# Kernel optimization log

Measured on AMD Instinct MI355X. Metric: run time of the kernel, lower is better.

Reference implementation:

```python
"""Hybrid decoder trunk: DEPTH post-norm (DeepNorm) layers, each a single mixer sub-layer with
parallel head groups: forgetting attention (FoX), chunkwise retention (RetNet) and stick-breaking
attention, all reading the same residual-stream input through one combined input projection,
each branch gated by SiLU(gate), concatenated over head groups into one output projection.

Inputs:
  x           (BATCH, SEQ, D_MODEL)
  w_in        (DEPTH, D_MODEL, 4*D_MIX + N_FOX_HEADS)   columns: [q | k | v | gate | forget-gate logits]
  b_fgate     (DEPTH, N_FOX_HEADS)
  ret_gn_gain (DEPTH, D_RET)
  w_out       (DEPTH, D_MIX, D_MODEL)
  ln_gain     (DEPTH, D_MODEL)
  ln_bias     (DEPTH, D_MODEL)
Output: (BATCH, SEQ, D_MODEL)
"""
import jax, jax.numpy as jnp
from jax import lax

D_MODEL = 1024
BATCH = 16
SEQ = 2048
DEPTH = 2

HEAD_DIM = 64
N_FOX_HEADS = 6
N_RET_HEADS = 6
N_SB_HEADS = 4
N_HEADS = N_FOX_HEADS + N_RET_HEADS + N_SB_HEADS
D_MIX = N_HEADS * HEAD_DIM
D_RET = N_RET_HEADS * HEAD_DIM
Q_BLOCK = 128
RET_CHUNK = 128
ROPE_BASE = 10000.0
LN_EPS = 1e-5
GN_EPS = 1e-5
DEEPNORM_ALPHA = (2 * DEPTH) ** 0.25
DEEPNORM_BETA = (8 * DEPTH) ** -0.25
FGATE_BIAS_MEAN = 3.0


def _layernorm(x, gain, bias):
    xf = x.astype(jnp.float32)
    mu = jnp.mean(xf, axis=-1, keepdims=True)
    var = jnp.mean(jnp.square(xf - mu), axis=-1, keepdims=True)
    return ((xf - mu) * lax.rsqrt(var + LN_EPS) * gain + bias).astype(x.dtype)


def _rotary(t, pos):
    half = t.shape[-1] // 2
    inv_freq = 1.0 / (ROPE_BASE ** (jnp.arange(half, dtype=jnp.float32) / half))
    ang = pos[:, None] * inv_freq[None, :]
    cos, sin = jnp.cos(ang), jnp.sin(ang)
    t1, t2 = t[..., :half], t[..., half:]
    return jnp.concatenate([t1 * cos - t2 * sin, t1 * sin + t2 * cos], axis=-1)


def _to_blocks(t, n_blocks, block):
    B, H = t.shape[0], t.shape[1]
    t = t.reshape((B, H, n_blocks, block) + t.shape[3:])
    return jnp.moveaxis(t, 2, 0)


def _from_blocks(o):
    nb, B, H, blk, d = o.shape
    return o.transpose(1, 0, 3, 2, 4).reshape(B, nb * blk, H * d)


def _fox_attention(q, k, v, c):
    B, H, S, d = q.shape
    nb = S // Q_BLOCK
    scale = d ** -0.5
    k_pos = jnp.arange(S)

    def block(args):
        qi, ci, i = args
        q_pos = i * Q_BLOCK + jnp.arange(Q_BLOCK)
        s = jnp.einsum('bhqd,bhkd->bhqk', qi, k).astype(jnp.float32) * scale
        s = s + ci[..., None] - c[:, :, None, :]
        s = jnp.where(k_pos[None, :] <= q_pos[:, None], s, -jnp.inf)
        p = jax.nn.softmax(s, axis=-1)
        return jnp.einsum('bhqk,bhkd->bhqd', p.astype(v.dtype), v)

    o = lax.map(block, (_to_blocks(q, nb, Q_BLOCK), _to_blocks(c, nb, Q_BLOCK), jnp.arange(nb)))
    return _from_blocks(o)


def _stick_breaking(q, k, v):
    B, H, S, d = q.shape
    nb = S // Q_BLOCK
    scale = d ** -0.5
    k_pos = jnp.arange(S)

    def block(args):
        qi, i = args
        q_pos = i * Q_BLOCK + jnp.arange(Q_BLOCK)
        z = jnp.einsum('bhqd,bhkd->bhqk', qi, k).astype(jnp.float32) * scale
        strict = k_pos[None, :] < q_pos[:, None]
        log_rem = jnp.where(strict, jax.nn.log_sigmoid(-z), 0.0)
        tail = lax.cumsum(log_rem, axis=3, reverse=True) - log_rem
        log_a = jax.nn.log_sigmoid(z) + tail
        a = jnp.where(strict, jnp.exp(log_a), 0.0)
        return jnp.einsum('bhqk,bhkd->bhqd', a.astype(v.dtype), v)

    o = lax.map(block, (_to_blocks(q, nb, Q_BLOCK), jnp.arange(nb)))
    return _from_blocks(o)


def _retention(q, k, v, gn_gain):
    B, H, S, d = q.shape
    C = RET_CHUNK
    nc = S // C
    pos = jnp.arange(S, dtype=jnp.float32)
    q = _rotary(q, pos)
    k = _rotary(k, pos) * (d ** -0.5)
    log_g = jnp.log(1.0 - 2.0 ** (-5.0 - jnp.arange(H, dtype=jnp.float32)))
    idx = jnp.arange(C, dtype=jnp.float32)
    diff = idx[:, None] - idx[None, :]
    intra_decay = jnp.where(diff >= 0, jnp.exp(jnp.maximum(diff, 0.0)[None] * log_g[:, None, None]), 0.0)
    query_decay = jnp.exp((idx[None, :] + 1.0) * log_g[:, None])
    key_decay = jnp.exp((C - 1.0 - idx[None, :]) * log_g[:, None])
    chunk_decay = jnp.exp(C * log_g)

    def step(state, inp):
        qc, kc, vc = inp
        scores = jnp.einsum('bhnd,bhmd->bhnm', qc, kc) * intra_decay
        o = jnp.einsum('bhnm,bhmv->bhnv', scores, vc)
        o = o + jnp.einsum('bhnd,bhdv->bhnv', qc, state) * query_decay[:, :, None]
        new_state = chunk_decay[:, None, None] * state + jnp.einsum(
            'bhmd,bhmv->bhdv', kc * key_decay[:, :, None], vc)
        return new_state, o

    state0 = jnp.zeros((B, H, d, d), jnp.float32)
    _, o = lax.scan(step, state0, (_to_blocks(q, nc, C), _to_blocks(k, nc, C), _to_blocks(v, nc, C)))
    o = o.transpose(1, 0, 3, 2, 4)
    o = o.reshape(B, S, H, d)
    mu = jnp.mean(o, axis=-1, keepdims=True)
    var = jnp.mean(jnp.square(o - mu), axis=-1, keepdims=True)
    o = (o - mu) * lax.rsqrt(var + GN_EPS) * gn_gain.astype(jnp.float32).reshape(H, d)
    return o.reshape(B, S, H * d)


def _hybrid_layer(x, w_in, b_fgate, gn_gain, w_out, ln_gain, ln_bias):
    B, S, _ = x.shape
    proj = jnp.einsum('bsd,de->bse', x, w_in)
    q = proj[..., :D_MIX]
    k = proj[..., D_MIX:2 * D_MIX]
    v = proj[..., 2 * D_MIX:3 * D_MIX]
    gate = proj[..., 3 * D_MIX:4 * D_MIX]
    f_logit = (proj[..., 4 * D_MIX:] + b_fgate).astype(jnp.float32)

    def heads(t):
        return t.reshape(B, S, N_HEADS, HEAD_DIM).transpose(0, 2, 1, 3)

    q, k, v = heads(q), heads(k), heads(v)
    f0, f1 = 0, N_FOX_HEADS
    r0, r1 = N_FOX_HEADS, N_FOX_HEADS + N_RET_HEADS

    c = lax.cumsum(jax.nn.log_sigmoid(f_logit), axis=1).transpose(0, 2, 1)
    o_fox = _fox_attention(q[:, f0:f1], k[:, f0:f1], v[:, f0:f1], c)
    o_ret = _retention(q[:, r0:r1].astype(jnp.float32), k[:, r0:r1].astype(jnp.float32),
                       v[:, r0:r1].astype(jnp.float32), gn_gain).astype(x.dtype)
    o_sb = _stick_breaking(q[:, r1:], k[:, r1:], v[:, r1:])

    y = jnp.concatenate([o_fox.astype(x.dtype), o_ret, o_sb.astype(x.dtype)], axis=-1) * jax.nn.silu(gate)
    out = jnp.einsum('bse,ed->bsd', y, w_out)
    return _layernorm(DEEPNORM_ALPHA * x + out, ln_gain, ln_bias)


def setup_inputs(seed: int = 0) -> dict:
    key = jax.random.key(seed)
    ks = jax.random.split(key, 10)
    std_in = D_MODEL ** -0.5
    x = jax.random.normal(ks[0], (BATCH, SEQ, D_MODEL), jnp.float32)
    w_qk = jax.random.normal(ks[1], (DEPTH, D_MODEL, 2 * D_MIX), jnp.float32) * std_in
    w_v = jax.random.normal(ks[2], (DEPTH, D_MODEL, D_MIX), jnp.float32) * (std_in * DEEPNORM_BETA)
    w_g = jax.random.normal(ks[3], (DEPTH, D_MODEL, D_MIX), jnp.float32) * std_in
    w_f = jax.random.normal(ks[4], (DEPTH, D_MODEL, N_FOX_HEADS), jnp.float32) * std_in
    w_in = jnp.concatenate([w_qk, w_v, w_g, w_f], axis=-1)
    b_fgate = FGATE_BIAS_MEAN + jax.random.normal(ks[5], (DEPTH, N_FOX_HEADS), jnp.float32)
    ret_gn_gain = 1.0 + 0.02 * jax.random.normal(ks[6], (DEPTH, D_RET), jnp.float32)
    w_out = jax.random.normal(ks[7], (DEPTH, D_MIX, D_MODEL), jnp.float32) * (D_MIX ** -0.5 * DEEPNORM_BETA)
    ln_gain = 1.0 + 0.02 * jax.random.normal(ks[8], (DEPTH, D_MODEL), jnp.float32)
    ln_bias = 0.02 * jax.random.normal(ks[9], (DEPTH, D_MODEL), jnp.float32)
    return {'x': x, 'w_in': w_in, 'b_fgate': b_fgate, 'ret_gn_gain': ret_gn_gain,
            'w_out': w_out, 'ln_gain': ln_gain, 'ln_bias': ln_bias}


def reference(x, w_in, b_fgate, ret_gn_gain, w_out, ln_gain, ln_bias):
    for layer in range(DEPTH):
        x = _hybrid_layer(x, w_in[layer], b_fgate[layer], ret_gn_gain[layer],
                          w_out[layer], ln_gain[layer], ln_bias[layer])
    return x
```

## Files before the change

kernel.hip:

```cpp
#include <hip/hip_runtime.h>
#include <hip/hip_cooperative_groups.h>
#include <cstdio>
#include <cstdint>
#include <cmath>
namespace cg = cooperative_groups;
namespace pg8 {
#define PG8_LAS __attribute__((address_space(3)))
typedef unsigned short bf16_t;
typedef short bf16x8 __attribute__((ext_vector_type(8)));
typedef float f32x4 __attribute__((ext_vector_type(4)));
typedef unsigned u32x4 __attribute__((ext_vector_type(4)));
constexpr int BM = 256, BK = 64, HALF = 128, HTB = HALF * BK * 2  , STAGE_BYTES = 8 * HTB, NXCD = 8, WGM = 8;

__host__ __device__ __forceinline__ int lds_byte(int r, int c) { const int st = (r >> 4) * 2 + (c >> 5), rr = r & 15, cc = c & 31, ob = rr * 64 + cc * 2; return st * 1024 + (ob ^ (((ob >> 9) & 1) << 5)); }
__host__ __device__ __forceinline__ void stage_rc(int b, int& R, int& C) { const int st = b / 1024, sb = b % 1024, swz = sb ^ (((sb >> 9) & 1) << 5); R = (st >> 1) * 16 + swz / 64; C = (st & 1) * 32 + (swz % 64) / 2; }
__host__ __device__ __forceinline__ int perm32(int rho) { const int n = rho >> 4, i = rho & 15; return 8 * (i >> 2) + 4 * n + (i & 3); }

struct Unit { int pm, pn; };
struct Gemm { const bf16_t* A; const bf16_t* Bt; int M, N, K; };

struct StaticOrder {
    int nM, nN, nwg, G, c;
    __host__ __device__ void init(int M, int N, int G_, int c_) { nM = M / BM; nN = N / BM; nwg = nM * nN; G = G_; c = c_; }
    __host__ __device__ bool next(int i, Unit& u) const {
// ... 37 lines not shown
#pragma unroll
                for (int bj = 0; bj < 2; ++bj) { f32x4 v0 = acc[ai][bj][m][0] + bv[bj][0], v1 = acc[ai][bj][m][1] + bv[bj][1];
                    if (ACT == 1) { f32x2 a = gelu_pk((f32x2){v0[0], v0[1]}), b = gelu_pk((f32x2){v0[2], v0[3]}), c = gelu_pk((f32x2){v1[0], v1[1]}), d = gelu_pk((f32x2){v1[2], v1[3]});
                        v0 = (f32x4){a.x, a.y, b.x, b.y}; v1 = (f32x4){c.x, c.y, d.x, d.y}; }
                    v0 = v0 * sc; v1 = v1 * sc; u32x4 w; w.x = cvt_pk_bf16(v0[0], v0[1]); w.y = cvt_pk_bf16(v0[2], v0[3]); w.z = cvt_pk_bf16(v1[0], v1[1]); w.w = cvt_pk_bf16(v1[2], v1[3]);
                    *(u32x4*)(rowp + bj * HALF) = w; } }
    }
};
struct EpiResid {
    static constexpr bool PERM = true, AFTER_DRAIN = false;
    const float* res; float* out; int ldc; float alpha;
    __device__ __forceinline__ void operator()(const f32x4 (&acc)[2][2][4][2], const Unit& u, int wr, int wc, int fr, int fq) const {
        const int row0 = u.pm * BM + wr * 64 + fr; const int col0 = u.pn * BM + wc * 32 + 8 * fq;
#pragma unroll
        for (int ai = 0; ai < 2; ++ai)
#pragma unroll
            for (int m = 0; m < 4; ++m) { const size_t ro = (size_t)(row0 + ai * HALF + m * 16) * ldc + col0;
#pragma unroll
                for (int bj = 0; bj < 2; ++bj) {
                    const f32x4 r0 = *(const f32x4*)(res + ro + bj * HALF), r1 = *(const f32x4*)(res + ro + bj * HALF + 4);
                    const f32x4 v0 = acc[ai][bj][m][0] + r0 * alpha, v1 = acc[ai][bj][m][1] + r1 * alpha;
                    *(f32x4*)(out + ro + bj * HALF) = v0; *(f32x4*)(out + ro + bj * HALF + 4) = v1; } }
    }
};
struct EpiInProj {
    static constexpr bool PERM = true, AFTER_DRAIN = false;
    bf16_t* O; const float* rope;
    __device__ __forceinline__ void operator()(const f32x4 (&acc)[2][2][4][2], const Unit& u, int wr, int wc, int fr, int fq) const {
        const int row0 = u.pm * BM + wr * 64 + fr;
#pragma unroll
        for (int bj = 0; bj < 2; ++bj) {
            const int colg = u.pn * BM + bj * HALF + wc * 32, col0 = colg + 8 * fq, head = colg >> 6;
            const bool isrot = (head >= 6 && head < 12) || (head >= 22 && head < 28);
            const float sc = head >= 16 ? 0.125f : 1.f;
            const int i0 = ((colg & 63) + 8 * fq) >> 1;
#pragma unroll
            for (int ai = 0; ai < 2; ++ai)
#pragma unroll
                for (int m = 0; m < 4; ++m) {
                    const int row = row0 + ai * HALF + m * 16;
                    f32x4 v0 = acc[ai][bj][m][0], v1 = acc[ai][bj][m][1];
                    if (isrot) {
                        const int pos = row & 2047;
                        const f32x4 c = *(const f32x4*)(rope + pos * 32 + i0), s = *(const f32x4*)(rope + 2048 * 32 + pos * 32 + i0);
                        f32x4 w0, w1;
                        w0[0] = (v0[0] * c[0] - v0[1] * s[0]) * sc; w0[1] = (v0[0] * s[0] + v0[1] * c[0]) * sc;
                        w0[2] = (v0[2] * c[1] - v0[3] * s[1]) * sc; w0[3] = (v0[2] * s[1] + v0[3] * c[1]) * sc;
                        w1[0] = (v1[0] * c[2] - v1[1] * s[2]) * sc; w1[1] = (v1[0] * s[2] + v1[1] * c[2]) * sc;
                        w1[2] = (v1[2] * c[3] - v1[3] * s[3]) * sc; w1[3] = (v1[2] * s[3] + v1[3] * c[3]) * sc;
                        v0 = w0; v1 = w1;
                    }
                    u32x4 w; w.x = cvt_pk_bf16(v0[0], v0[1]); w.y = cvt_pk_bf16(v0[2], v0[3]); w.z = cvt_pk_bf16(v1[0], v1[1]); w.w = cvt_pk_bf16(v1[2], v1[3]);
                    *(u32x4*)(O + (size_t)row * 4096 + col0) = w;
                }
        }
    }
};
template <class Epi, class Sched, bool ALIGN_EPI = false, bool SP2 = false>
__device__ __forceinline__ void gemm_phase(PG8_LAS unsigned char* lds, const Gemm g, const Sched& S, const Epi& E) {
    int tid = threadIdx.x; asm volatile("" : "+v"(tid));
    const int wid = __builtin_amdgcn_readfirstlane(tid >> 6), lane = tid & 63, wr = wid >> 2, wc = wid & 3, fr = lane & 15, fq = lane >> 4;
    const int K = g.K, nt = K / BK;
    unsigned voffA[2], voffB[2];
#pragma unroll
    for (int i = 0; i < 2; ++i) { int R, C; stage_rc(tid * 16 + i * 8192, R, C); const int Rb = Epi::PERM ? ((R & ~31) + perm32(R & 31)) : R;
        voffA[i] = (unsigned)(R * K + C) * 2u; voffB[i] = (unsigned)(Rb * K + C) * 2u; }
    const size_t kstep = (size_t)(BK * 2);
    const size_t hstep = (size_t)HALF * K * 2;
    const size_t tstep = 2 * hstep;
    const unsigned ldsw = (unsigned)wid * 1024u;
    const int aoff = lds_byte(wr * 64 + fr, fq * 8), boff = lds_byte(wc * 32 + fr, fq * 8);
#define PG8_SA(b, h) (((b) * 2 + (h)) * HTB)
#define PG8_SB(b, h) ((4 + (b) * 2 + (h)) * HTB)
#define PG8_STAGE(bufoff, gbase, voff) do { _Pragma("unroll") for (int _i = 0; _i < 2; ++_i) \
        __builtin_amdgcn_global_load_lds((const unsigned*)((const char*)(gbase) + (voff)[_i]), (PG8_LAS unsigned*)(lds + (bufoff) + ldsw + _i * 8192), 16, 0, 0); } while (0)
#define PG8_LDA(dst, b, h) do { _Pragma("unroll") for (int m = 0; m < 4; ++m) _Pragma("unroll") for (int k = 0; k < 2; ++k) dst[m][k] = *(const PG8_LAS bf16x8*)(lds + PG8_SA(b, h) + aoff + m * 2048 + k * 1024); } while (0)
#define PG8_LDB(dst, b, h) do { _Pragma("unroll") for (int n = 0; n < 2; ++n) _Pragma("unroll") for (int k = 0; k < 2; ++k) dst[n][k] = *(const PG8_LAS bf16x8*)(lds + PG8_SB(b, h) + boff + n * 2048 + k * 1024); } while (0)
#define PG8_MMA(ai, bj, At, Bt) do { __builtin_amdgcn_s_setprio(1); _Pragma("unroll") for (int m = 0; m < 4; ++m) _Pragma("unroll") for (int n = 0; n < 2; ++n) _Pragma("unroll") for (int k = 0; k < 2; ++k) \
        acc[ai][bj][m][n] = __builtin_amdgcn_mfma_f32_16x16x32_bf16(Bt[n][k], At[m][k], acc[ai][bj][m][n], 0, 0, 0); __builtin_amdgcn_s_setprio(0); } while (0)
#define PG8_WAIT_V(n) asm volatile("s_waitcnt vmcnt(" #n ")" ::: "memory")
#define PG8_WAIT_L(n) asm volatile("s_waitcnt lgkmcnt(" #n ")" ::: "memory")
#define PG8_BAR __builtin_amdgcn_s_barrier()
#define PG8_SCHED __builtin_amdgcn_sched_barrier(0)
    Unit cur, nxt; int ui = 0;
// ... 284 lines not shown
            float var = 0.f;
            mu = (mu + __shfl_xor(mu, 1)) * (1.f / 64.f);
#pragma unroll
            for (int d = 0; d < 32; ++d) { o[d] -= mu; var += o[d] * o[d]; }
            var += __shfl_xor(var, 1);
            const float rs = rsqrtf(var * (1.f / 64.f) + GN_EPS); const float* gg = P.gn_gain + l * (HR * 64) + hr * 64 + dh * 32;
#pragma unroll
            for (int d = 0; d < 32; ++d) o[d] = o[d] * rs * gg[d];
        } else {
            float R = 0.f;
            for (int s = t - 1; s >= 0; --s) {
                const float z = dot64(q, base + (size_t)s * NQ + 1024) * 0.125f, ls = logsig_acc(z), a = expf(ls + R); R += ls - z;
                axpy64(o, 1.f, a, base + (size_t)s * NQ + 2048 + dh * 32);
            }
        }
        const bf16_t* gr = base + (size_t)t * NQ + 3072 + dh * 32;
        bf16_t* yr = Y + ((size_t)b * SEQ + t) * DM + hh * 64 + dh * 32;
#pragma unroll
        for (int i = 0; i < 4; ++i) { float g[8], gt[8]; unpack8(((const u32x4*)gr)[i], gt);
#pragma unroll
            for (int e = 0; e < 8; ++e) g[e] = o[8 * i + e] * gt[e] / (1.f + expf(-gt[e]));
            u32x4 w; w.x = pk2(g[0], g[1]); w.y = pk2(g[2], g[3]); w.z = pk2(g[4], g[5]); w.w = pk2(g[6], g[7]); ((u32x4*)yr)[i] = w; }
    }
}

typedef short bf16x8 __attribute__((ext_vector_type(8)));
typedef short s16x4 __attribute__((ext_vector_type(4)));
typedef float f32x16 __attribute__((ext_vector_type(16)));
typedef float f32x2_t __attribute__((ext_vector_type(2)));
typedef __bf16 bf16x2_t __attribute__((ext_vector_type(2)));
__device__ __forceinline__ unsigned cvtpk(float lo, float hi) { f32x2_t v = {lo, hi}; bf16x2_t b = __builtin_convertvector(v, bf16x2_t); return __builtin_bit_cast(unsigned, b); }
#define PACK8(P, B) __builtin_bit_cast(bf16x8, (u32x4){cvtpk(P[B], P[B + 1]), cvtpk(P[B + 2], P[B + 3]), cvtpk(P[B + 4], P[B + 5]), cvtpk(P[B + 6], P[B + 7])})
#define MFMA32(a, b, c) __builtin_amdgcn_mfma_f32_32x32x16_bf16((a), (b), (c), 0, 0, 0)
__device__ __forceinline__ int crow(int r, int hi) { return (r & 3) + 8 * (r >> 2) + 4 * hi; }
constexpr int KP = 72, VP = 68, SP = 68;
constexpr int L_K = 0, L_V = L_K + 2 * 64 * KP * 2, L_C2 = L_V + 2 * 64 * VP * 2, L_WSF = L_C2 + SEQ * 4, L_STG = L_WSF + 8 * 64 * 4, L_FLG = L_STG + 8 * 32 * SP * 4, L_QW = L_FLG + 64, L_KT = L_QW + 16, L_ST = L_KT + 2 * 64 * KP * 2, L_MIX_END = L_ST + 64 * KP * 2;
static_assert(L_MIX_END <= LDS_BYTES, "mixer LDS map");
constexpr float C2S = 0.125f * 1.4426950408889634f;
constexpr float SB_CUT = -160.f;

template <int MODE> __device__ __forceinline__ void attn_unit(const Params& P, int l, int b, int hh, int qb_arg, unsigned char* lds) {
    int tid = threadIdx.x; asm volatile("" : "+v"(tid));
    const int lane = tid & 63, wave = __builtin_amdgcn_readfirstlane(tid >> 6), r32 = lane & 31, hi = lane >> 5;
    const bf16_t* base = (const bf16_t*)(P.ws + WS_QKVG) + (size_t)b * SEQ * NQ + hh * 64;
    bf16_t* Ks = (bf16_t*)(lds + L_K); bf16_t* Vt = (bf16_t*)(lds + L_V); float* c2s = (float*)(lds + L_C2);
    bf16_t* Ktt = (bf16_t*)(lds + L_KT); bf16_t* St = (bf16_t*)(lds + L_ST);
    float* wsf = (float*)(lds + L_WSF) + wave * 64; float* stg = (float*)(lds + L_STG) + wave * (32 * SP);
    const float lg2 = (MODE == 2) ? log2f(1.f - exp2f(-5.f - (float)(hh - HF))) : 0.f;
    f32x16 sacc;
#pragma unroll
    for (int r = 0; r < 16; ++r) sacc[r] = 0.f;
  for (int qb = (MODE == 2 ? 0 : qb_arg); qb <= (MODE == 2 ? 7 : qb_arg); ++qb) {
    const int q0 = qb * 256, qw0 = q0 + wave * 32, t = qw0 + r32;
    const int NT = (MODE == 2) ? 4 : 4 * (qb + 1);
    __syncthreads();
    float ct2 = 0.f;
    if (MODE == 0) {
        const float* cg_ = (const float*)(P.ws + WS_C) + (size_t)(b * HF + hh) * SEQ;
        for (int i = tid; i < q0 + 256; i += 512) c2s[i] = cg_[i] * LOG2E;
        ct2 = cg_[t] * LOG2E;
    }
    bf16x8 qf[4];
#pragma unroll
    for (int d0 = 0; d0 < 4; ++d0) qf[d0] = *(const bf16x8*)(base + (size_t)t * NQ + d0 * 16 + hi * 8);
    const int lk_key = tid >> 3, lk_ch = tid & 7, lv_key = tid & 63, lv_ch = tid >> 6;
    const bf16_t* kg = base + 1024 + (size_t)lk_key * NQ + lk_ch * 8;
    const bf16_t* vg = base + 2048 + (size_t)lv_key * NQ + lv_ch * 8;
    const int kt0 = (MODE == 1) ? NT - 1 : (MODE == 2 ? 4 * qb : 0), kstep = (MODE == 1) ? -1 : 1;
    const bf16_t* kg2 = base + 1024 + (size_t)lv_key * NQ + lv_ch * 8;
    u32x4 kreg = *(const u32x4*)(kg + (size_t)kt0 * 64 * NQ), vreg = *(const u32x4*)(vg + (size_t)kt0 * 64 * NQ), kreg2 = {0u, 0u, 0u, 0u};
    if (MODE == 2) kreg2 = *(const u32x4*)(kg2 + (size_t)kt0 * 64 * NQ);
    f32x16 o0, o1;
#pragma unroll
    for (int r = 0; r < 16; ++r) { o0[r] = 0.f; o1[r] = 0.f; }
    if (MODE == 2) {
        if (qb > 0) {
#pragma unroll
            for (int d0 = 0; d0 < 4; ++d0) {
                const bf16x8 s0 = *(const bf16x8*)(St + r32 * KP + d0 * 16 + hi * 8), s1 = *(const bf16x8*)(St + (32 + r32) * KP + d0 * 16 + hi * 8);
                o0 = MFMA32(qf[d0], s0, o0); o1 = MFMA32(qf[d0], s1, o1);
            }
            if (hi == 0) wsf[r32] = __builtin_amdgcn_exp2f((float)(t - q0) * lg2);
            __builtin_amdgcn_wave_barrier();
#pragma unroll
            for (int g = 0; g < 4; ++g) { const f32x4 a = *(const f32x4*)(wsf + 8 * g + 4 * hi);
#pragma unroll
                for (int j = 0; j < 4; ++j) { o0[4 * g + j] *= a[j]; o1[4 * g + j] *= a[j]; } }
            __builtin_amdgcn_wave_barrier();
            if (wave < 4) { const float gC = __builtin_amdgcn_exp2f(256.f * lg2);
#pragma unroll
                for (int r = 0; r < 16; ++r) sacc[r] *= gC; }
        }
    }
    float m = -INFINITY, lsum = 0.f, R = 0.f;
    bool wdone = false;
    volatile int* flg = (volatile int*)(lds + L_FLG);
    for (int it = 0; it < NT; ++it) {
        const int kt = kt0 + kstep * it;
        if (MODE == 1) { if (lane == 0) flg[(it & 1) * 8 + wave] = wdone ? 1 : 0; }
        bf16_t* Kb = Ks + (it & 1) * (64 * KP); bf16_t* Vb = Vt + (it & 1) * (64 * VP);
        *(u32x4*)(Kb + lk_key * KP + lk_ch * 8) = kreg;
        { bf16_t* vd = Vb + (lv_ch * 8) * VP + lv_key;
          vd[0 * VP] = (bf16_t)(vreg.x & 0xffffu); vd[1 * VP] = (bf16_t)(vreg.x >> 16); vd[2 * VP] = (bf16_t)(vreg.y & 0xffffu); vd[3 * VP] = (bf16_t)(vreg.y >> 16);
          vd[4 * VP] = (bf16_t)(vreg.z & 0xffffu); vd[5 * VP] = (bf16_t)(vreg.z >> 16); vd[6 * VP] = (bf16_t)(vreg.w & 0xffffu); vd[7 * VP] = (bf16_t)(vreg.w >> 16); }
        if (MODE == 2) {
            bf16_t* kd = Ktt + (it & 1) * (64 * KP) + (lv_ch * 8) * KP + lv_key;
            const float f = __builtin_amdgcn_exp2f((float)(q0 + 256 - (64 * kt + lv_key)) * lg2);
            kd[0 * KP] = (bf16_t)f2bf(bflo(kreg2.x) * f); kd[1 * KP] = (bf16_t)f2bf(bfhi(kreg2.x) * f); kd[2 * KP] = (bf16_t)f2bf(bflo(kreg2.y) * f); kd[3 * KP] = (bf16_t)f2bf(bfhi(kreg2.y) * f);
            kd[4 * KP] = (bf16_t)f2bf(bflo(kreg2.z) * f); kd[5 * KP] = (bf16_t)f2bf(bfhi(kreg2.z) * f); kd[6 * KP] = (bf16_t)f2bf(bflo(kreg2.w) * f); kd[7 * KP] = (bf16_t)f2bf(bfhi(kreg2.w) * f);
        }
        __syncthreads();
        if (MODE == 1) { int alld = 1;
#pragma unroll
            for (int w = 0; w < 8; ++w) alld &= flg[(it & 1) * 8 + w];
            if (alld) break; }
        if (it + 1 < NT) { kreg = *(const u32x4*)(kg + (size_t)(kt + kstep) * 64 * NQ); vreg = *(const u32x4*)(vg + (size_t)(kt + kstep) * 64 * NQ);
            if (MODE == 2) kreg2 = *(const u32x4*)(kg2 + (size_t)(kt + kstep) * 64 * NQ); }
        if (64 * kt <= qw0 + 31 && !(MODE == 1 && wdone)) {
            f32x16 p0, p1;
#pragma unroll
            for (int r = 0; r < 16; ++r) { p0[r] = 0.f; p1[r] = 0.f; }
#pragma unroll
            for (int d0 = 0; d0 < 4; ++d0) {
                const bf16x8 ka = *(const bf16x8*)(Kb + r32 * KP + d0 * 16 + hi * 8), kb2 = *(const bf16x8*)(Kb + (32 + r32) * KP + d0 * 16 + hi * 8);
                p0 = MFMA32(ka, qf[d0], p0); p1 = MFMA32(kb2, qf[d0], p1);
            }
            const int key0 = 64 * kt + 4 * hi;
            if (MODE == 0) {
                const float* cs = c2s + key0;
#pragma unroll
                for (int g = 0; g < 4; ++g) { const f32x4 ca = *(const f32x4*)(cs + 8 * g), cb = *(const f32x4*)(cs + 32 + 8 * g);
#pragma unroll
                    for (int j = 0; j < 4; ++j) { p0[4 * g + j] = p0[4 * g + j] * C2S + (ct2 - ca[j]); p1[4 * g + j] = p1[4 * g + j] * C2S + (ct2 - cb[j]); } }
                if (64 * kt + 63 > qw0) {
#pragma unroll
                    for (int r = 0; r < 16; ++r) { const int key = key0 + (r & 3) + 8 * (r >> 2); if (key > t) p0[r] = -INFINITY; if (key + 32 > t) p1[r] = -INFINITY; }
                }
                float mx = fmaxf(p0[0], p1[0]);
#pragma unroll
                for (int r = 1; r < 16; ++r) mx = fmaxf(mx, fmaxf(p0[r], p1[r]));
                mx = fmaxf(mx, __shfl_xor(mx, 32));
                const float mn = fmaxf(m, mx), alpha = __builtin_amdgcn_exp2f(m - mn);
                float ps = 0.f;
#pragma unroll
                for (int r = 0; r < 16; ++r) { p0[r] = __builtin_amdgcn_exp2f(p0[r] - mn); p1[r] = __builtin_amdgcn_exp2f(p1[r] - mn); ps += p0[r] + p1[r]; }
                lsum = lsum * alpha + ps; m = mn;
                if (__any(alpha != 1.f)) {
                    if (hi == 0) wsf[r32] = alpha;
                    __builtin_amdgcn_wave_barrier();
#pragma unroll
                    for (int g = 0; g < 4; ++g) { const f32x4 a = *(const f32x4*)(wsf + 8 * g + 4 * hi);
#pragma unroll
                        for (int j = 0; j < 4; ++j) { o0[4 * g + j] *= a[j]; o1[4 * g + j] *= a[j]; } }
                    __builtin_amdgcn_wave_barrier();
                }
            } else if (MODE == 1) {
                const bool diag = (64 * kt + 63 >= qw0);
#pragma unroll
                for (int r = 0; r < 16; ++r) { p0[r] *= C2S; p1[r] *= C2S; }
                if (diag) {
#pragma unroll
                    for (int r = 0; r < 16; ++r) { const int key = key0 + (r & 3) + 8 * (r >> 2); if (key >= t) p0[r] = -1e30f; if (key + 32 >= t) p1[r] = -1e30f; }
                }
                float lr[32];
#pragma unroll
                for (int r = 0; r < 16; ++r) {
                    const float za = p0[r], zb = p1[r];
                    const float spa = __builtin_amdgcn_logf(1.f + __builtin_amdgcn_exp2f(-fabsf(za))), spb = __builtin_amdgcn_logf(1.f + __builtin_amdgcn_exp2f(-fabsf(zb)));
                    lr[r] = (fminf(za, 0.f) - spa) - za; lr[16 + r] = (fminf(zb, 0.f) - spb) - zb;
                }
                float SI[9]; SI[8] = 0.f;
#pragma unroll
                for (int i = 7; i >= 0; --i) SI[i] = SI[i + 1] + ((lr[4 * i] + lr[4 * i + 1]) + (lr[4 * i + 2] + lr[4 * i + 3]));
                float E[8];
#pragma unroll
                for (int i = 0; i < 8; ++i) { const float snd = hi ? SI[i] : SI[i + 1]; E[i] = SI[i + 1] + __shfl_xor(snd, 32); }
                const float T = SI[0] + __shfl_xor(SI[0], 32);
#pragma unroll
                for (int i = 0; i < 8; ++i) {
                    const float bs = R + E[i];
                    const float w2 = lr[4 * i + 3], w1 = w2 + lr[4 * i + 2], w0 = w1 + lr[4 * i + 1];
                    if (i < 4) { p0[4 * i + 3] = __builtin_amdgcn_exp2f(p0[4 * i + 3] + lr[4 * i + 3] + bs); p0[4 * i + 2] = __builtin_amdgcn_exp2f(p0[4 * i + 2] + lr[4 * i + 2] + bs + w2);
                                 p0[4 * i + 1] = __builtin_amdgcn_exp2f(p0[4 * i + 1] + lr[4 * i + 1] + bs + w1); p0[4 * i + 0] = __builtin_amdgcn_exp2f(p0[4 * i + 0] + lr[4 * i + 0] + bs + w0); }
                    else { const int q = 4 * (i - 4);
                                 p1[q + 3] = __builtin_amdgcn_exp2f(p1[q + 3] + lr[4 * i + 3] + bs); p1[q + 2] = __builtin_amdgcn_exp2f(p1[q + 2] + lr[4 * i + 2] + bs + w2);
                                 p1[q + 1] = __builtin_amdgcn_exp2f(p1[q + 1] + lr[4 * i + 1] + bs + w1); p1[q + 0] = __builtin_amdgcn_exp2f(p1[q + 0] + lr[4 * i + 0] + bs + w0); }
                }
                R += T;
                wdone = __all(R < SB_CUT);
            } else {
                const bool diag = (64 * kt + 63 > qw0);
#pragma unroll
                for (int r = 0; r < 16; ++r) { const int key = key0 + (r & 3) + 8 * (r >> 2);
                    p0[r] *= __builtin_amdgcn_exp2f((float)(t - key) * lg2); p1[r] *= __builtin_amdgcn_exp2f((float)(t - key - 32) * lg2);
                    if (diag) { if (key > t) p0[r] = 0.f; if (key + 32 > t) p1[r] = 0.f; } }
            }
#pragma unroll
            for (int blk = 0; blk < 2; ++blk)
#pragma unroll
                for (int s = 0; s < 2; ++s) {
                    const bf16x8 pf = blk ? PACK8(p1, 8 * s) : PACK8(p0, 8 * s);
                    const bf16_t* vp = Vb + r32 * VP + blk * 32 + 16 * s + 4 * hi;
                    const s16x4 a0 = *(const s16x4*)(vp), a1 = *(const s16x4*)(vp + 8), b0 = *(const s16x4*)(vp + 32 * VP), b1 = *(const s16x4*)(vp + 32 * VP + 8);
                    o0 = MFMA32(pf, __builtin_shufflevector(a0, a1, 0, 1, 2, 3, 4, 5, 6, 7), o0);
                    o1 = MFMA32(pf, __builtin_shufflevector(b0, b1, 0, 1, 2, 3, 4, 5, 6, 7), o1);
                }
        }
        if (MODE == 2 && wave < 4) {
            const bf16_t* Ktb = Ktt + (it & 1) * (64 * KP) + (32 * (wave & 1) + r32) * KP + hi * 8;
            const bf16_t* Vtb = Vb + (32 * (wave >> 1) + r32) * VP + hi * 8;
#pragma unroll
            for (int ks = 0; ks < 4; ++ks) {
                const bf16x8 ka = *(const bf16x8*)(Ktb + 16 * ks);
                const s16x4 v0 = *(const s16x4*)(Vtb + 16 * ks), v1 = *(const s16x4*)(Vtb + 16 * ks + 4);
                sacc = MFMA32(ka, __builtin_shufflevector(v0, v1, 0, 1, 2, 3, 4, 5, 6, 7), sacc);
            }
        }
    }
    if (MODE == 0) {
        lsum += __shfl_xor(lsum, 32);
        if (hi == 0) wsf[r32] = 1.f / lsum;
        __builtin_amdgcn_wave_barrier();
    }
#pragma unroll
    for (int g = 0; g < 4; ++g) {
        f32x4 a = {1.f, 1.f, 1.f, 1.f};
        if (MODE == 0) a = *(const f32x4*)(wsf + 8 * g + 4 * hi);
#pragma unroll
        for (int j = 0; j < 4; ++j) { const int row = 8 * g + 4 * hi + j; stg[row * SP + r32] = o0[4 * g + j] * a[j]; stg[row * SP + 32 + r32] = o1[4 * g + j] * a[j]; }
    }
    __builtin_amdgcn_wave_barrier();
    bf16_t* Y = (bf16_t*)(P.ws + WS_Y) + ((size_t)b * SEQ + qw0) * DM + hh * 64;
    const float* gg = P.gn_gain + l * (HR * 64) + (MODE == 2 ? (hh - HF) * 64 : 0);
#pragma unroll
    for (int i = 0; i < 8; ++i) {
        const int row = i * 4 + (lane >> 4), ch = lane & 15;
        f32x4 ov = *(const f32x4*)(stg + row * SP + ch * 4);
        if (MODE == 2) {
            float s = (ov[0] + ov[1]) + (ov[2] + ov[3]);
            s += __shfl_xor(s, 1); s += __shfl_xor(s, 2); s += __shfl_xor(s, 4); s += __shfl_xor(s, 8);
            const float mu = s * (1.f / 64.f); ov = ov - mu;
            float v2 = (ov[0] * ov[0] + ov[1] * ov[1]) + (ov[2] * ov[2] + ov[3] * ov[3]);
            v2 += __shfl_xor(v2, 1); v2 += __shfl_xor(v2, 2); v2 += __shfl_xor(v2, 4); v2 += __shfl_xor(v2, 8);
            const float rs = rsqrtf(v2 * (1.f / 64.f) + GN_EPS); const f32x4 gv = *(const f32x4*)(gg + ch * 4);
            ov = ov * rs * gv;
        }
        const u32x2 gt = *(const u32x2*)(base + (size_t)(qw0 + row) * NQ + 3072 + ch * 4);
        const float g0 = bflo(gt.x), g1 = bfhi(gt.x), g2 = bflo(gt.y), g3 = bfhi(gt.y);
        u32x2 w; w.x = cvtpk(ov[0] * g0 / (1.f + __expf(-g0)), ov[1] * g1 / (1.f + __expf(-g1))); w.y = cvtpk(ov[2] * g2 / (1.f + __expf(-g2)), ov[3] * g3 / (1.f + __expf(-g3)));
        *(u32x2*)(Y + (size_t)row * DM + ch * 4) = w;
    }
    if (MODE == 2 && wave < 4 && qb < 7) {
        bf16_t* sp = St + (32 * (wave >> 1) + r32) * KP + 32 * (wave & 1) + 4 * hi;
#pragma unroll
        for (int g = 0; g < 4; ++g) { u32x2 w; w.x = cvtpk(sacc[4 * g], sacc[4 * g + 1]); w.y = cvtpk(sacc[4 * g + 2], sacc[4 * g + 3]); *(u32x2*)(sp + 8 * g) = w; }
    }
  }
}

__device__ __forceinline__ void mixer_phase(const Params& P, int l, unsigned char* lds, int slot) {
    unsigned* ctr = (unsigned*)(P.ws + WS_CTR) + 16 * slot;
    volatile int* qw = (volatile int*)(lds + L_QW);
    for (;;) {
        __syncthreads();
        if (threadIdx.x == 0) qw[0] = (int)atomicAdd(ctr, 1u);
        __syncthreads();
        const int u = qw[0];
        if (u >= 96 + 8 * 160) break;
        if (u < 96) { if (MIX_MASK & 2) attn_unit<2>(P, l, u / 6, HF + u % 6, 0, lds); }
        else { const int v = u - 96, qb = 7 - v / 160, idx = v % 160;
            if (idx < 96) { if (MIX_MASK & 1) attn_unit<0>(P, l, idx / 6, idx % 6, qb, lds); }
            else { if (MIX_MASK & 4) attn_unit<1>(P, l, (idx - 96) / 4, HF + HR + (idx - 96) % 4, qb, lds); } }
    }
    __syncthreads();
}

__device__ __forceinline__ void phase4(const Params& P, int l, unsigned char* lds) {
    int tid = threadIdx.x; asm volatile("" : "+v"(tid));
    const int lane = tid & 63, wave = tid >> 6;
    const int gw = blockIdx.x * 8 + wave, NGW = gridDim.x * 8;
    float* wfs = (float*)lds;
    if (l + 1 < NL) { stage_wf(P, l + 1, wfs); }
    __syncthreads();
    const float* gp = P.ln_gain + l * DM; const float* bp = P.ln_bias + l * DM;
    f32x4 g[4], bb[4];
#pragma unroll
    for (int j = 0; j < 4; ++j) { g[j] = ((const f32x4*)gp)[lane + 64 * j]; bb[j] = ((const f32x4*)bp)[lane + 64 * j]; }
    for (int m = gw; m < MTOK; m += NGW) {
        f32x4* xr = (f32x4*)(P.out + (size_t)m * DM) + lane; f32x4 v[4]; float s = 0.f;
#pragma unroll
        for (int j = 0; j < 4; ++j) { v[j] = xr[64 * j]; s += (v[j].x + v[j].y) + (v[j].z + v[j].w); }
        const float mean = wave_sum(s) * (1.f / DM); float s2 = 0.f;
#pragma unroll
        for (int j = 0; j < 4; ++j) { v[j] = v[j] - mean; s2 += (v[j].x * v[j].x + v[j].y * v[j].y) + (v[j].z * v[j].z + v[j].w * v[j].w); }
        const float rstd = rsqrtf(wave_sum(s2) * (1.f / DM) + LN_EPS);
#pragma unroll
        for (int j = 0; j < 4; ++j) { v[j] = v[j] * rstd * g[j] + bb[j]; xr[64 * j] = v[j]; }
        if (l + 1 < NL) row_emit(v, (bf16_t*)(P.ws + WS_XB) + (size_t)m * DM, wfs, (float*)(P.ws + WS_FLOG) + (size_t)m * 8, lane);
    }
    __syncthreads();
}

#if NAIVE_MIX
__global__ void __launch_bounds__(512) naive_mix_kernel(Params P, int l) { naive_mixers(P, l); }
#endif
__global__ void __launch_bounds__(512) hybrid_fwd(Params P) {
    extern __shared__ __attribute__((aligned(16))) unsigned char lds[];
    cg::grid_group grid = cg::this_grid();
    unsigned char* ws = P.ws;
    const int lo = P.ph_lo, hi = P.ph_hi;
#define RUN(k) (lo <= (k) && (k) < hi)
#define SEAM(k) do { if (RUN(k) && RUN((k) + 1)) grid.sync(); } while (0)
    if (RUN(0)) phase0(P, lds);
    SEAM(0);
#pragma unroll
    for (int l = 0; l < NL; ++l) {
        if (RUN(1 + 4 * l)) {
          fgate_cumsum(P, l);
          pg8::Gemm g{(const bf16_t*)(ws + WS_XB), (const bf16_t*)(ws + WS_WIN) + (size_t)l * NQ * DM, MTOK, NQ, DM};
          pg8::StaticOrder S; S.init(MTOK, NQ, (int)gridDim.x, (int)blockIdx.x);
          pg8::EpiInProj E{(bf16_t*)(ws + WS_QKVG), (const float*)(ws + WS_ROPE)};
          pg8::gemm_phase<pg8::EpiInProj, pg8::StaticOrder, true, true>((PG8_LAS unsigned char*)lds, g, S, E);
#ifdef PROBE_GEMM2
          grid.sync(); pg8::gemm_phase<pg8::EpiInProj, pg8::StaticOrder, true, true>((PG8_LAS unsigned char*)lds, g, S, E);
#endif
        }
        SEAM(1 + 4 * l);
        if (RUN(2 + 4 * l)) { mixer_phase(P, l, lds, l);
#ifdef PROBE_MIX2
            grid.sync(); mixer_phase(P, l, lds, 2 + l);
#endif
        }
        SEAM(2 + 4 * l);
        if (RUN(3 + 4 * l)) {
          pg8::Gemm g{(const bf16_t*)(ws + WS_Y), (const bf16_t*)(ws + WS_WOUT) + (size_t)l * DM * DM, MTOK, DM, DM};
          pg8::StaticOrder S; S.init(MTOK, DM, (int)gridDim.x, (int)blockIdx.x);
          pg8::EpiResid E{l == 0 ? P.x : P.out, P.out, DM, DN_ALPHA};
          pg8::gemm_phase<pg8::EpiResid, pg8::StaticOrder, true, true>((PG8_LAS unsigned char*)lds, g, S, E); }
        SEAM(3 + 4 * l);
        if (RUN(4 + 4 * l)) phase4(P, l, lds);
        SEAM(4 + 4 * l);
    }
#undef RUN
#undef SEAM
}

extern "C" void kernel_launch(void* const* d_in, const int* in_sizes, int n_in, void* d_out, int out_size, void* d_ws, size_t ws_size, hipStream_t stream) {
    static int grid_blocks = 0;
    if (grid_blocks == 0) {
        if (n_in != 7 || out_size != MTOK * DM || ws_size < WS_END) { fprintf(stderr, "kernel_launch: unexpected shapes (n_in %d out %d ws %zu)\n", n_in, out_size, ws_size); grid_blocks = -1; return; }
        int dev = 0, cus = 0, per_cu = 0;
        (void)hipGetDevice(&dev);
        (void)hipDeviceGetAttribute(&cus, hipDeviceAttributeMultiprocessorCount, dev);
        if (hipFuncSetAttribute((const void*)hybrid_fwd, hipFuncAttributeMaxDynamicSharedMemorySize, LDS_BYTES) != hipSuccess) { fprintf(stderr, "kernel_launch: hipFuncSetAttribute failed\n"); grid_blocks = -1; return; }
        if (hipOccupancyMaxActiveBlocksPerMultiprocessor(&per_cu, (const void*)hybrid_fwd, 512, LDS_BYTES) != hipSuccess || per_cu < 1) { fprintf(stderr, "kernel_launch: occupancy query failed (%d)\n", per_cu); per_cu = 1; (void)hipGetLastError(); }
        grid_blocks = cus * per_cu;
    }
    if (grid_blocks < 0) return;
    Params p{};
    p.x = (const float*)d_in[0]; p.w_in = (const float*)d_in[1]; p.b_fgate = (const float*)d_in[2]; p.gn_gain = (const float*)d_in[3];
    p.w_out = (const float*)d_in[4]; p.ln_gain = (const float*)d_in[5]; p.ln_bias = (const float*)d_in[6];
    p.out = (float*)d_out; p.ws = (unsigned char*)d_ws;
#if NAIVE_MIX
// ... 16 lines not shown
```

Baseline: 1.563 ms.

## Rework attention mixer inner loop: transpose-read LDS, lazy softmax rescale, deeper prefetch

Folds the softmax scale (times log2e) into the FoX and stick-breaking Q/K projection epilogue, so the mixer no longer multiplies scores by C2S. K and V tiles are now stored row-major and read with ds_read_tr16 transpose loads instead of scalar transposed LDS stores. The key loop is unrolled by two with a two-deep register prefetch of K/V. FoX online softmax now rescales the accumulator only when the running max grows past a threshold. The gate loads are also hoisted before the epilogue. Together these aim to cut LDS store traffic, VALU work and rescale overhead in the mixer, in exchange for more registers and a lazy-max scheme whose numerical safety depends on the threshold.

```diff
diff --git a/kernel.hip b/kernel.hip
--- a/kernel.hip
+++ b/kernel.hip
@@ -93,7 +93,8 @@
         for (int bj = 0; bj < 2; ++bj) {
             const int colg = u.pn * BM + bj * HALF + wc * 32, col0 = colg + 8 * fq, head = colg >> 6;
             const bool isrot = (head >= 6 && head < 12) || (head >= 22 && head < 28);
-            const float sc = head >= 16 ? 0.125f : 1.f;
+            const float sc = (head < 6 || (head >= 12 && head < 16)) ? 0.125f * 1.4426950408889634f : (head >= 16 ? 0.125f : 1.f);
+            const bool issc = (head < 6 || (head >= 12 && head < 16));
             const int i0 = ((colg & 63) + 8 * fq) >> 1;
 #pragma unroll
             for (int ai = 0; ai < 2; ++ai)
@@ -111,6 +112,7 @@
                         w1[2] = (v1[2] * c[3] - v1[3] * s[3]) * sc; w1[3] = (v1[2] * s[3] + v1[3] * c[3]) * sc;
                         v0 = w0; v1 = w1;
                     }
+                    if (issc) { v0 = v0 * sc; v1 = v1 * sc; }
                     u32x4 w; w.x = cvt_pk_bf16(v0[0], v0[1]); w.y = cvt_pk_bf16(v0[2], v0[3]); w.z = cvt_pk_bf16(v1[0], v1[1]); w.w = cvt_pk_bf16(v1[2], v1[3]);
                     *(u32x4*)(O + (size_t)row * 4096 + col0) = w;
                 }
@@ -461,11 +463,14 @@
 __device__ __forceinline__ unsigned cvtpk(float lo, float hi) { f32x2_t v = {lo, hi}; bf16x2_t b = __builtin_convertvector(v, bf16x2_t); return __builtin_bit_cast(unsigned, b); }
 #define PACK8(P, B) __builtin_bit_cast(bf16x8, (u32x4){cvtpk(P[B], P[B + 1]), cvtpk(P[B + 2], P[B + 3]), cvtpk(P[B + 4], P[B + 5]), cvtpk(P[B + 6], P[B + 7])})
 #define MFMA32(a, b, c) __builtin_amdgcn_mfma_f32_32x32x16_bf16((a), (b), (c), 0, 0, 0)
+typedef short v4i16_t __attribute__((ext_vector_type(4)));
+__device__ __forceinline__ s16x4 vtr(const bf16_t* p) { return __builtin_bit_cast(s16x4, __builtin_amdgcn_ds_read_tr16_b64_v4i16((__attribute__((address_space(3))) v4i16_t*)p)); }
 __device__ __forceinline__ int crow(int r, int hi) { return (r & 3) + 8 * (r >> 2) + 4 * hi; }
 constexpr int KP = 72, VP = 68, SP = 68;
-constexpr int L_K = 0, L_V = L_K + 2 * 64 * KP * 2, L_C2 = L_V + 2 * 64 * VP * 2, L_WSF = L_C2 + SEQ * 4, L_STG = L_WSF + 8 * 64 * 4, L_FLG = L_STG + 8 * 32 * SP * 4, L_QW = L_FLG + 64, L_KT = L_QW + 16, L_ST = L_KT + 2 * 64 * KP * 2, L_MIX_END = L_ST + 64 * KP * 2;
+constexpr int L_K = 0, L_V = L_K + 2 * 64 * KP * 2, L_C2 = L_V + 2 * 64 * KP * 2, L_WSF = L_C2 + SEQ * 4, L_STG = L_WSF + 8 * 64 * 4, L_FLG = L_STG + 8 * 32 * SP * 4, L_QW = L_FLG + 64, L_KT = L_QW + 16, L_ST = L_KT + 2 * 64 * KP * 2, L_MIX_END = L_ST + 64 * KP * 2;
 static_assert(L_MIX_END <= LDS_BYTES, "mixer LDS map");
 constexpr float C2S = 0.125f * 1.4426950408889634f;
+constexpr float FOX_THR = 6.f;
 constexpr float SB_CUT = -160.f;
 
 template <int MODE> __device__ __forceinline__ void attn_unit(const Params& P, int l, int b, int hh, int qb_arg, unsigned char* lds) {
@@ -494,11 +499,12 @@
     for (int d0 = 0; d0 < 4; ++d0) qf[d0] = *(const bf16x8*)(base + (size_t)t * NQ + d0 * 16 + hi * 8);
     const int lk_key = tid >> 3, lk_ch = tid & 7, lv_key = tid & 63, lv_ch = tid >> 6;
     const bf16_t* kg = base + 1024 + (size_t)lk_key * NQ + lk_ch * 8;
-    const bf16_t* vg = base + 2048 + (size_t)lv_key * NQ + lv_ch * 8;
-    const int kt0 = (MODE == 1) ? NT - 1 : (MODE == 2 ? 4 * qb : 0), kstep = (MODE == 1) ? -1 : 1;
-    const bf16_t* kg2 = base + 1024 + (size_t)lv_key * NQ + lv_ch * 8;
-    u32x4 kreg = *(const u32x4*)(kg + (size_t)kt0 * 64 * NQ), vreg = *(const u32x4*)(vg + (size_t)kt0 * 64 * NQ), kreg2 = {0u, 0u, 0u, 0u};
-    if (MODE == 2) kreg2 = *(const u32x4*)(kg2 + (size_t)kt0 * 64 * NQ);
+    const bf16_t* vg = base + 2048 + (size_t)lk_key * NQ + lk_ch * 8;
+    const int kt0 = (MODE != 2) ? NT - 1 : 4 * qb, kstep = (MODE != 2) ? -1 : 1;
+    u32x4 kreg[2], vreg[2];
+#pragma unroll
+    for (int u = 0; u < 2; ++u) { kreg[u] = *(const u32x4*)(kg + (size_t)(kt0 + u * kstep) * 64 * NQ); vreg[u] = *(const u32x4*)(vg + (size_t)(kt0 + u * kstep) * 64 * NQ); }
+    const int i16 = lane & 15, tq = i16 >> 2, tp = i16 & 3, tb = (lane >> 4) & 1;
     f32x16 o0, o1;
 #pragma unroll
     for (int r = 0; r < 16; ++r) { o0[r] = 0.f; o1[r] = 0.f; }
@@ -521,46 +527,49 @@
                 for (int r = 0; r < 16; ++r) sacc[r] *= gC; }
         }
     }
-    float m = -INFINITY, lsum = 0.f, R = 0.f;
+    float m_run = 0.f, lsum = 0.f, R = 0.f; bool first = true;
     bool wdone = false;
     volatile int* flg = (volatile int*)(lds + L_FLG);
-    for (int it = 0; it < NT; ++it) {
+    bool stop = false;
+    for (int it0 = 0; it0 < NT && !stop; it0 += 2) {
+#pragma unroll
+      for (int u = 0; u < 2; ++u) {
+        const int it = it0 + u;
         const int kt = kt0 + kstep * it;
         if (MODE == 1) { if (lane == 0) flg[(it & 1) * 8 + wave] = wdone ? 1 : 0; }
-        bf16_t* Kb = Ks + (it & 1) * (64 * KP); bf16_t* Vb = Vt + (it & 1) * (64 * VP);
-        *(u32x4*)(Kb + lk_key * KP + lk_ch * 8) = kreg;
-        { bf16_t* vd = Vb + (lv_ch * 8) * VP + lv_key;
-          vd[0 * VP] = (bf16_t)(vreg.x & 0xffffu); vd[1 * VP] = (bf16_t)(vreg.x >> 16); vd[2 * VP] = (bf16_t)(vreg.y & 0xffffu); vd[3 * VP] = (bf16_t)(vreg.y >> 16);
-          vd[4 * VP] = (bf16_t)(vreg.z & 0xffffu); vd[5 * VP] = (bf16_t)(vreg.z >> 16); vd[6 * VP] = (bf16_t)(vreg.w & 0xffffu); vd[7 * VP] = (bf16_t)(vreg.w >> 16); }
+        bf16_t* Kb = Ks + (it & 1) * (64 * KP); bf16_t* Vb = Vt + (it & 1) * (64 * KP); bf16_t* Vd = Ktt + (it & 1) * (64 * KP);
+        *(u32x4*)(Kb + lk_key * KP + lk_ch * 8) = kreg[u];
+        *(u32x4*)(Vb + lk_key * KP + lk_ch * 8) = vreg[u];
         if (MODE == 2) {
-            bf16_t* kd = Ktt + (it & 1) * (64 * KP) + (lv_ch * 8) * KP + lv_key;
-            const float f = __builtin_amdgcn_exp2f((float)(q0 + 256 - (64 * kt + lv_key)) * lg2);
-            kd[0 * KP] = (bf16_t)f2bf(bflo(kreg2.x) * f); kd[1 * KP] = (bf16_t)f2bf(bfhi(kreg2.x) * f); kd[2 * KP] = (bf16_t)f2bf(bflo(kreg2.y) * f); kd[3 * KP] = (bf16_t)f2bf(bfhi(kreg2.y) * f);
-            kd[4 * KP] = (bf16_t)f2bf(bflo(kreg2.z) * f); kd[5 * KP] = (bf16_t)f2bf(bfhi(kreg2.z) * f); kd[6 * KP] = (bf16_t)f2bf(bflo(kreg2.w) * f); kd[7 * KP] = (bf16_t)f2bf(bfhi(kreg2.w) * f);
+            const float f = __builtin_amdgcn_exp2f((float)(q0 + 256 - (64 * kt + lk_key)) * lg2); const u32x4 vr = vreg[u]; u32x4 w;
+            w.x = cvtpk(bflo(vr.x) * f, bfhi(vr.x) * f); w.y = cvtpk(bflo(vr.y) * f, bfhi(vr.y) * f); w.z = cvtpk(bflo(vr.z) * f, bfhi(vr.z) * f); w.w = cvtpk(bflo(vr.w) * f, bfhi(vr.w) * f);
+            *(u32x4*)(Vd + lk_key * KP + lk_ch * 8) = w;
         }
         __syncthreads();
         if (MODE == 1) { int alld = 1;
 #pragma unroll
             for (int w = 0; w < 8; ++w) alld &= flg[(it & 1) * 8 + w];
-            if (alld) break; }
-        if (it + 1 < NT) { kreg = *(const u32x4*)(kg + (size_t)(kt + kstep) * 64 * NQ); vreg = *(const u32x4*)(vg + (size_t)(kt + kstep) * 64 * NQ);
-            if (MODE == 2) kreg2 = *(const u32x4*)(kg2 + (size_t)(kt + kstep) * 64 * NQ); }
+            if (alld) { stop = true; break; } }
+        if (it + 2 < NT) { kreg[u] = *(const u32x4*)(kg + (size_t)(kt + 2 * kstep) * 64 * NQ); vreg[u] = *(const u32x4*)(vg + (size_t)(kt + 2 * kstep) * 64 * NQ); }
         if (64 * kt <= qw0 + 31 && !(MODE == 1 && wdone)) {
             f32x16 p0, p1;
-#pragma unroll
-            for (int r = 0; r < 16; ++r) { p0[r] = 0.f; p1[r] = 0.f; }
+            const int key0 = 64 * kt + 4 * hi;
+            if (MODE == 0) {
+                const float* cs = c2s + key0; const float bm = ct2 - m_run;
+#pragma unroll
+                for (int g = 0; g < 4; ++g) { const f32x4 ca = *(const f32x4*)(cs + 8 * g), cb = *(const f32x4*)(cs + 32 + 8 * g);
+#pragma unroll
+                    for (int j = 0; j < 4; ++j) { p0[4 * g + j] = bm - ca[j]; p1[4 * g + j] = bm - cb[j]; } }
+            } else {
+#pragma unroll
+                for (int r = 0; r < 16; ++r) { p0[r] = 0.f; p1[r] = 0.f; }
+            }
 #pragma unroll
             for (int d0 = 0; d0 < 4; ++d0) {
                 const bf16x8 ka = *(const bf16x8*)(Kb + r32 * KP + d0 * 16 + hi * 8), kb2 = *(const bf16x8*)(Kb + (32 + r32) * KP + d0 * 16 + hi * 8);
                 p0 = MFMA32(ka, qf[d0], p0); p1 = MFMA32(kb2, qf[d0], p1);
             }
-            const int key0 = 64 * kt + 4 * hi;
             if (MODE == 0) {
-                const float* cs = c2s + key0;
-#pragma unroll
-                for (int g = 0; g < 4; ++g) { const f32x4 ca = *(const f32x4*)(cs + 8 * g), cb = *(const f32x4*)(cs + 32 + 8 * g);
-#pragma unroll
-                    for (int j = 0; j < 4; ++j) { p0[4 * g + j] = p0[4 * g + j] * C2S + (ct2 - ca[j]); p1[4 * g + j] = p1[4 * g + j] * C2S + (ct2 - cb[j]); } }
                 if (64 * kt + 63 > qw0) {
 #pragma unroll
                     for (int r = 0; r < 16; ++r) { const int key = key0 + (r & 3) + 8 * (r >> 2); if (key > t) p0[r] = -INFINITY; if (key + 32 > t) p1[r] = -INFINITY; }
@@ -569,24 +578,30 @@
 #pragma unroll
                 for (int r = 1; r < 16; ++r) mx = fmaxf(mx, fmaxf(p0[r], p1[r]));
                 mx = fmaxf(mx, __shfl_xor(mx, 32));
-                const float mn = fmaxf(m, mx), alpha = __builtin_amdgcn_exp2f(m - mn);
+                if (first || __any(mx > FOX_THR)) {
+                    const float delta = first ? mx : fmaxf(mx, 0.f);
+                    m_run += delta;
+#pragma unroll
+                    for (int r = 0; r < 16; ++r) { p0[r] -= delta; p1[r] -= delta; }
+                    if (!first) {
+                        const float alpha = __builtin_amdgcn_exp2f(-delta);
+                        lsum *= alpha;
+                        if (hi == 0) wsf[r32] = alpha;
+                        __builtin_amdgcn_wave_barrier();
+#pragma unroll
+                        for (int g = 0; g < 4; ++g) { const f32x4 a = *(const f32x4*)(wsf + 8 * g + 4 * hi);
+#pragma unroll
+                            for (int j = 0; j < 4; ++j) { o0[4 * g + j] *= a[j]; o1[4 * g + j] *= a[j]; } }
+                        __builtin_amdgcn_wave_barrier();
+                    }
+                    first = false;
+                }
                 float ps = 0.f;
 #pragma unroll
-                for (int r = 0; r < 16; ++r) { p0[r] = __builtin_amdgcn_exp2f(p0[r] - mn); p1[r] = __builtin_amdgcn_exp2f(p1[r] - mn); ps += p0[r] + p1[r]; }
-                lsum = lsum * alpha + ps; m = mn;
-                if (__any(alpha != 1.f)) {
-                    if (hi == 0) wsf[r32] = alpha;
-                    __builtin_amdgcn_wave_barrier();
-#pragma unroll
-                    for (int g = 0; g < 4; ++g) { const f32x4 a = *(const f32x4*)(wsf + 8 * g + 4 * hi);
-#pragma unroll
-                        for (int j = 0; j < 4; ++j) { o0[4 * g + j] *= a[j]; o1[4 * g + j] *= a[j]; } }
-                    __builtin_amdgcn_wave_barrier();
-                }
+                for (int r = 0; r < 16; ++r) { p0[r] = __builtin_amdgcn_exp2f(p0[r]); p1[r] = __builtin_amdgcn_exp2f(p1[r]); ps += p0[r] + p1[r]; }
+                lsum += ps;
             } else if (MODE == 1) {
                 const bool diag = (64 * kt + 63 >= qw0);
-#pragma unroll
-                for (int r = 0; r < 16; ++r) { p0[r] *= C2S; p1[r] *= C2S; }
                 if (diag) {
 #pragma unroll
                     for (int r = 0; r < 16; ++r) { const int key = key0 + (r & 3) + 8 * (r >> 2); if (key >= t) p0[r] = -1e30f; if (key + 32 >= t) p1[r] = -1e30f; }
@@ -624,28 +639,32 @@
                     p0[r] *= __builtin_amdgcn_exp2f((float)(t - key) * lg2); p1[r] *= __builtin_amdgcn_exp2f((float)(t - key - 32) * lg2);
                     if (diag) { if (key > t) p0[r] = 0.f; if (key + 32 > t) p1[r] = 0.f; } }
             }
-#pragma unroll
-            for (int blk = 0; blk < 2; ++blk)
+            { const bf16_t* vbase = Vb + (4 * hi + tq) * KP + 16 * tb + 4 * tp;
+#pragma unroll
+              for (int blk = 0; blk < 2; ++blk)
 #pragma unroll
                 for (int s = 0; s < 2; ++s) {
                     const bf16x8 pf = blk ? PACK8(p1, 8 * s) : PACK8(p0, 8 * s);
-                    const bf16_t* vp = Vb + r32 * VP + blk * 32 + 16 * s + 4 * hi;
-                    const s16x4 a0 = *(const s16x4*)(vp), a1 = *(const s16x4*)(vp + 8), b0 = *(const s16x4*)(vp + 32 * VP), b1 = *(const s16x4*)(vp + 32 * VP + 8);
+                    const bf16_t* vp = vbase + (blk * 32 + 16 * s) * KP;
+                    const s16x4 a0 = vtr(vp), a1 = vtr(vp + 8 * KP), b0 = vtr(vp + 32), b1 = vtr(vp + 8 * KP + 32);
                     o0 = MFMA32(pf, __builtin_shufflevector(a0, a1, 0, 1, 2, 3, 4, 5, 6, 7), o0);
                     o1 = MFMA32(pf, __builtin_shufflevector(b0, b1, 0, 1, 2, 3, 4, 5, 6, 7), o1);
-                }
+                } }
         }
         if (MODE == 2 && wave < 4) {
-            const bf16_t* Ktb = Ktt + (it & 1) * (64 * KP) + (32 * (wave & 1) + r32) * KP + hi * 8;
-            const bf16_t* Vtb = Vb + (32 * (wave >> 1) + r32) * VP + hi * 8;
+            const bf16_t* ka_base = Kb + (8 * hi + tq) * KP + 32 * (wave & 1) + 16 * tb + 4 * tp;
+            const bf16_t* vb_base = Vd + (8 * hi + tq) * KP + 32 * (wave >> 1) + 16 * tb + 4 * tp;
 #pragma unroll
             for (int ks = 0; ks < 4; ++ks) {
-                const bf16x8 ka = *(const bf16x8*)(Ktb + 16 * ks);
-                const s16x4 v0 = *(const s16x4*)(Vtb + 16 * ks), v1 = *(const s16x4*)(Vtb + 16 * ks + 4);
-                sacc = MFMA32(ka, __builtin_shufflevector(v0, v1, 0, 1, 2, 3, 4, 5, 6, 7), sacc);
+                const s16x4 a0 = vtr(ka_base + (16 * ks) * KP), a1 = vtr(ka_base + (16 * ks + 4) * KP), v0 = vtr(vb_base + (16 * ks) * KP), v1 = vtr(vb_base + (16 * ks + 4) * KP);
+                sacc = MFMA32(__builtin_shufflevector(a0, a1, 0, 1, 2, 3, 4, 5, 6, 7), __builtin_shufflevector(v0, v1, 0, 1, 2, 3, 4, 5, 6, 7), sacc);
             }
         }
-    }
+      }
+    }
+    u32x2 gts[8];
+#pragma unroll
+    for (int i = 0; i < 8; ++i) gts[i] = *(const u32x2*)(base + (size_t)(qw0 + i * 4 + (lane >> 4)) * NQ + 3072 + (lane & 15) * 4);
     if (MODE == 0) {
         lsum += __shfl_xor(lsum, 32);
         if (hi == 0) wsf[r32] = 1.f / lsum;
@@ -674,7 +693,7 @@
             const float rs = rsqrtf(v2 * (1.f / 64.f) + GN_EPS); const f32x4 gv = *(const f32x4*)(gg + ch * 4);
             ov = ov * rs * gv;
         }
-        const u32x2 gt = *(const u32x2*)(base + (size_t)(qw0 + row) * NQ + 3072 + ch * 4);
+        const u32x2 gt = gts[i];
         const float g0 = bflo(gt.x), g1 = bfhi(gt.x), g2 = bflo(gt.y), g3 = bfhi(gt.y);
         u32x2 w; w.x = cvtpk(ov[0] * g0 / (1.f + __expf(-g0)), ov[1] * g1 / (1.f + __expf(-g1))); w.y = cvtpk(ov[2] * g2 / (1.f + __expf(-g2)), ov[3] * g3 / (1.f + __expf(-g3)));
         *(u32x2*)(Y + (size_t)row * DM + ch * 4) = w;
@@ -687,7 +706,7 @@
   }
 }
 
-__device__ __forceinline__ void mixer_phase(const Params& P, int l, unsigned char* lds, int slot) {
+__device__ __forceinline__ void mixer_phase(const Params& P, int l, unsigned char* lds, int slot, int tmask = 7) {
     unsigned* ctr = (unsigned*)(P.ws + WS_CTR) + 16 * slot;
     volatile int* qw = (volatile int*)(lds + L_QW);
     for (;;) {
@@ -696,10 +715,10 @@
         __syncthreads();
         const int u = qw[0];
         if (u >= 96 + 8 * 160) break;
-        if (u < 96) { if (MIX_MASK & 2) attn_unit<2>(P, l, u / 6, HF + u % 6, 0, lds); }
+        if (u < 96) { if (tmask & 2) attn_unit<2>(P, l, u / 6, HF + u % 6, 0, lds); }
         else { const int v = u - 96, qb = 7 - v / 160, idx = v % 160;
-            if (idx < 96) { if (MIX_MASK & 1) attn_unit<0>(P, l, idx / 6, idx % 6, qb, lds); }
-            else { if (MIX_MASK & 4) attn_unit<1>(P, l, (idx - 96) / 4, HF + HR + (idx - 96) % 4, qb, lds); } }
+            if (idx < 96) { if (tmask & 1) attn_unit<0>(P, l, idx / 6, idx % 6, qb, lds); }
+            else { if (tmask & 4) attn_unit<1>(P, l, (idx - 96) / 4, HF + HR + (idx - 96) % 4, qb, lds); } }
     }
     __syncthreads();
 }
@@ -757,7 +776,7 @@
         SEAM(1 + 4 * l);
         if (RUN(2 + 4 * l)) { mixer_phase(P, l, lds, l);
 #ifdef PROBE_MIX2
-            grid.sync(); mixer_phase(P, l, lds, 2 + l);
+            grid.sync(); mixer_phase(P, l, lds, 2 + l, PROBE_MIX2);
 #endif
         }
         SEAM(2 + 4 * l);
```

Measured after the change: 1.504 ms. 1.04x faster.
